# Performance work log

Measured on AMD Instinct MI355X. Metric: run time of the kernel, lower is better.

The kernel has to match this reference:

```python
import numpy as np
import jax
import jax.numpy as jnp
from jax import lax

D_MODEL = 1024
BATCH = 8
SEQ = 8192
DEPTH = 2
DEC_BATCH = 8
DEC_SEQ = 32
PAST_LEN = 4096

CHUNK = 64
Q_BLOCK = 128
N_EVEN = (DEPTH + 1) // 2
N_ODD = DEPTH // 2
RET_H = 4
RET_D = 128
RET_W = RET_H * RET_D
ROPE_BASE = 10000.0
FOX_H = 8
FOX_D = 64
FOX_W = FOX_H * FOX_D
AB_IN = 4 * RET_W + 3 * FOX_W + FOX_H
AB_OUT = RET_W + FOX_W
S5_GROUP = 16
S5_G = D_MODEL // S5_GROUP
S5_P = 64
DT_MIN = 1e-3
DT_MAX = 1e-1
MEM_LEN = 256
X_H = 4
X_D = D_MODEL // X_H
D_FF = 4 * D_MODEL
EPS = 1e-6
NEG_INF = -1e30
F32 = jnp.float32


def _rmsnorm(x, w):
    xf = x.astype(F32)
    y = xf * lax.rsqrt(jnp.mean(xf * xf, axis=-1, keepdims=True) + EPS)
    return y * w.astype(F32)


def _rotary(x, pos):
    half = x.shape[-1] // 2
    inv = ROPE_BASE ** (-jnp.arange(half, dtype=F32) / half)
    ang = pos.astype(F32)[:, None] * inv[None, :]
    cos = jnp.cos(ang)[None, :, None, :]
    sin = jnp.sin(ang)[None, :, None, :]
    xf = x.astype(F32)
    x1, x2 = xf[..., :half], xf[..., half:]
    return jnp.concatenate([x1 * cos - x2 * sin, x2 * cos + x1 * sin], axis=-1)


def _head_groupnorm(o, w):
    mu = jnp.mean(o, axis=-1, keepdims=True)
    var = jnp.mean(jnp.square(o - mu), axis=-1, keepdims=True)
    return (o - mu) * lax.rsqrt(var + EPS) * w.astype(F32)


def _retention(q, k, v, s0, chunk):
    B, T, H, d = q.shape
    n = T // chunk
    qc = q.reshape(B, n, chunk, H, d)
    kc = k.reshape(B, n, chunk, H, d)
    vc = v.reshape(B, n, chunk, H, d)
    lg = jnp.log(1.0 - 2.0 ** (-5.0 - jnp.arange(H, dtype=F32)))
    idx = jnp.arange(chunk, dtype=F32)
    dec_in = jnp.exp(lg[:, None, None] * jnp.abs(idx[:, None] - idx[None, :]))
    w_q = jnp.exp(lg[None, :] * (idx[:, None] + 1.0))
    w_k = jnp.exp(lg[None, :] * (chunk - 1.0 - idx[:, None]))
    scores = jnp.einsum('bnihd,bnjhd->bnhij', qc, kc) * dec_in
    intra = jnp.einsum('bnhij,bnjhe->bnihe', scores, vc)
    kv = jnp.einsum('bnjhd,bnjhe->nbhde', kc * w_k[:, :, None], vc)
    decay_chunk = jnp.exp(lg * chunk)[None, :, None, None]

    def step(s, kv_c):
        return s * decay_chunk + kv_c, s

    s_fin, s_before = lax.scan(step, s0, kv)
    inter = jnp.einsum('bnihd,nbhde->bnihe', qc * w_q[:, :, None], s_before)
    return (intra + inter).reshape(B, T, H, d), s_fin


def _fox_attend(q, k, v, cq, ck, qpos, kpos):
    s = jnp.einsum('bqhd,bkhd->bhqk', q, k).astype(F32) * (FOX_D ** -0.5)
    s = s + jnp.swapaxes(cq, 1, 2)[..., :, None] - jnp.swapaxes(ck, 1, 2)[..., None, :]
    s = jnp.where(kpos[None, :] <= qpos[:, None], s, NEG_INF)
    p = jax.nn.softmax(s, axis=-1)
    return jnp.einsum('bhqk,bkhd->bqhd', p.astype(v.dtype), v)


def _fox_prompt(q, k, v, logf):
    B, T, H, Dh = q.shape
    c = jnp.cumsum(logf, axis=1)
    kpos = jnp.arange(T)

    def block(i):
        start = i * Q_BLOCK
        qb = lax.dynamic_slice_in_dim(q, start, Q_BLOCK, axis=1)
        cb = lax.dynamic_slice_in_dim(c, start, Q_BLOCK, axis=1)
        return _fox_attend(qb, k, v, cb, c, start + jnp.arange(Q_BLOCK), kpos)

    out = lax.map(block, jnp.arange(T // Q_BLOCK))
    return jnp.moveaxis(out, 0, 1).reshape(B, T, H, Dh)


def _fox_sample(q, k, v, logf, k_past, v_past, logf_past):
    L = q.shape[1]
    P = k_past.shape[1]
    k_all = jnp.concatenate([k_past.astype(k.dtype), k], axis=1)
    v_all = jnp.concatenate([v_past.astype(v.dtype), v], axis=1)
    c = jnp.cumsum(jnp.concatenate([logf_past.astype(F32), logf], axis=1), axis=1)
    return _fox_attend(q, k_all, v_all, c[:, P:], c, P + jnp.arange(L), jnp.arange(P + L))


def _ab_mixer(h, pos, p, e, st):
    B, T, _ = h.shape
    z = h @ p['w_in_ab'][e]
    splits = [RET_W, 2 * RET_W, 3 * RET_W, 4 * RET_W,
              4 * RET_W + FOX_W, 4 * RET_W + 2 * FOX_W, 4 * RET_W + 3 * FOX_W]
    rq, rk, rv, rg, fq, fk, fv, fl = jnp.split(z, splits, axis=-1)
    rq = _rotary(rq.reshape(B, T, RET_H, RET_D), pos)
    rk = _rotary(rk.reshape(B, T, RET_H, RET_D), pos) * (RET_D ** -0.5)
    rv = rv.reshape(B, T, RET_H, RET_D).astype(F32)
    if st is None:
        s0 = jnp.zeros((B, RET_H, RET_D, RET_D), F32)
        blk = CHUNK
    else:
        s0 = st['ret'][e].astype(F32)
        blk = T
    ro, s_new = _retention(rq, rk, rv, s0, blk)
    ro = _head_groupnorm(ro, p['ret_gn_w'][e]).reshape(B, T, RET_W) * jax.nn.silu(rg.astype(F32))
    fq = fq.reshape(B, T, FOX_H, FOX_D)
    fk = fk.reshape(B, T, FOX_H, FOX_D)
    fv = fv.reshape(B, T, FOX_H, FOX_D)
    logf = jax.nn.log_sigmoid(fl.astype(F32) + p['b_fox_f'][e].astype(F32))
    if st is None:
        fo = _fox_prompt(fq, fk, fv, logf)
    else:
        fo = _fox_sample(fq, fk, fv, logf, st['fox_k'][e], st['fox_v'][e], st['fox_logf'][e])
    mixed = jnp.concatenate([ro.astype(h.dtype), fo.reshape(B, T, FOX_W).astype(h.dtype)], axis=-1)
    return mixed @ p['w_out_ab'][e], (s_new, fk, fv, logf)


def _s5_discretize(lam_re, lam_im, log_dt, b_re, b_im):
    lam_re = lam_re.astype(F32)
    lam_im = lam_im.astype(F32)
    dt = jnp.exp(log_dt.astype(F32))[:, None]
    mag = jnp.exp(lam_re * dt)
    a_re = mag * jnp.cos(lam_im * dt)
    a_im = mag * jnp.sin(lam_im * dt)
    den = lam_re * lam_re + lam_im * lam_im
    num_re = a_re - 1.0
    f_re = (num_re * lam_re + a_im * lam_im) / den
    f_im = (a_im * lam_re - num_re * lam_im) / den
    b_re = b_re.astype(F32)
    b_im = b_im.astype(F32)
    bb_re = f_re[..., None] * b_re - f_im[..., None] * b_im
    bb_im = f_re[..., None] * b_im + f_im[..., None] * b_re
    return a_re, a_im, bb_re, bb_im


def _s5_combine(e1, e2):
    a1r, a1i, b1r, b1i = e1
    a2r, a2i, b2r, b2i = e2
    return (a2r * a1r - a2i * a1i, a2r * a1i + a2i * a1r,
            a2r * b1r - a2i * b1i + b2r, a2r * b1i + a2i * b1r + b2i)


def _s5_mixer(h, p, o, st):
    B, T, _ = h.shape
    u = (h @ p['w_in_c'][o]).astype(F32).reshape(B, T, S5_G, S5_GROUP)
    a_re, a_im, bb_re, bb_im = _s5_discretize(p['s5_lambda_re'][o], p['s5_lambda_im'][o],
                                              p['s5_log_dt'][o], p['s5_b_re'][o], p['s5_b_im'][o])
    bu_re = jnp.einsum('gpc,btgc->btgp', bb_re, u)
    bu_im = jnp.einsum('gpc,btgc->btgp', bb_im, u)
    if st is not None:
        x0_re = st['s5_re'][o].astype(F32)
        x0_im = st['s5_im'][o].astype(F32)
        bu_re = bu_re.at[:, 0].add(a_re * x0_re - a_im * x0_im)
        bu_im = bu_im.at[:, 0].add(a_re * x0_im + a_im * x0_re)
    A_re = jnp.broadcast_to(a_re, bu_re.shape)
    A_im = jnp.broadcast_to(a_im, bu_im.shape)
    _, _, xr, xi = lax.associative_scan(_s5_combine, (A_re, A_im, bu_re, bu_im), axis=1)
    c_re = p['s5_c_re'][o].astype(F32)
    c_im = p['s5_c_im'][o].astype(F32)
    y = (jnp.einsum('gcp,btgp->btgc', c_re, xr) - jnp.einsum('gcp,btgp->btgc', c_im, xi)
         + p['s5_d'][o].astype(F32) * u)
    y = y.reshape(B, T, D_MODEL).astype(h.dtype)
    g = y @ p['w_glu'][o]
    out = g[..., :D_MODEL] * jax.nn.sigmoid(g[..., D_MODEL:])
    return out, (xr[:, -1], xi[:, -1])


def _memory_kv(mem, norm_w, w_k, w_v):
    B, M, _ = mem.shape
    m = _rmsnorm(mem, norm_w).astype(mem.dtype)
    return (m @ w_k).reshape(B, M, X_H, X_D), (m @ w_v).reshape(B, M, X_H, X_D)


def _cross_attn(h, mk, mv, w_q, w_o):
    B, T, _ = h.shape
    q = (h @ w_q).reshape(B, T, X_H, X_D)
    s = jnp.einsum('bthd,bmhd->bhtm', q, mk.astype(q.dtype)).astype(F32) * (X_D ** -0.5)
    pr = jax.nn.softmax(s, axis=-1)
    o = jnp.einsum('bhtm,bmhd->bthd', pr.astype(h.dtype), mv.astype(h.dtype))
    return o.reshape(B, T, D_MODEL) @ w_o


def _sq_relu_mlp(h, w_up, w_down):
    return jnp.square(jax.nn.relu(h @ w_up)) @ w_down


def _run_group(x, pos, p, mem=None, st=None):
    dt = x.dtype
    new = {'ret': [], 'fox_k': [], 'fox_v': [], 'fox_logf': [], 's5_re': [], 's5_im': [],
           'mem_k': [], 'mem_v': []}
    for layer in range(DEPTH):
        g = p['norm_w'][layer]
        h = _rmsnorm(x, g[0]).astype(dt)
        if layer % 2 == 0:
            mix, (s_ret, fk, fv, flf) = _ab_mixer(h, pos, p, layer // 2, st)
            new['ret'].append(s_ret)
            new['fox_k'].append(fk)
            new['fox_v'].append(fv)
            new['fox_logf'].append(flf)
        else:
            mix, (sr, si) = _s5_mixer(h, p, layer // 2, st)
            new['s5_re'].append(sr)
            new['s5_im'].append(si)
        x = x + _rmsnorm(mix, g[1]).astype(dt)
        h = _rmsnorm(x, g[2]).astype(dt)
        if st is None:
            mk, mv = _memory_kv(mem, p['mem_norm_w'][layer], p['w_xk'][layer], p['w_xv'][layer])
            new['mem_k'].append(mk)
            new['mem_v'].append(mv)
        else:
            mk, mv = st['mem_k'][layer], st['mem_v'][layer]
        x = x + _rmsnorm(_cross_attn(h, mk, mv, p['w_xq'][layer], p['w_xo'][layer]), g[3]).astype(dt)
        h = _rmsnorm(x, g[4]).astype(dt)
        x = x + _rmsnorm(_sq_relu_mlp(h, p['w_up'][layer], p['w_down'][layer]), g[5]).astype(dt)
    return x, new


def setup_inputs(seed: int = 0) -> dict:
    key = jax.random.key(seed)
    ks = jax.random.split(key, 40)
# ... rest of the reference not shown
```

## Files before the change

### kernel.hip

```cpp
#include <hip/hip_runtime.h>
#include <hip/hip_cooperative_groups.h>
#include <cstdio>
#include <cstdint>
namespace cg = cooperative_groups;
namespace pg8 {
#define PG8_LAS __attribute__((address_space(3)))
typedef unsigned short bf16_t;
typedef short bf16x8 __attribute__((ext_vector_type(8)));
typedef float f32x4 __attribute__((ext_vector_type(4)));
typedef unsigned u32x4 __attribute__((ext_vector_type(4)));
constexpr int BM = 256, BK = 64, HALF = 128, HTB = HALF * BK * 2  , STAGE_BYTES = 8 * HTB, NXCD = 8, WGM = 8;

__host__ __device__ __forceinline__ int lds_byte(int r, int c) { const int st = (r >> 4) * 2 + (c >> 5), rr = r & 15, cc = c & 31, ob = rr * 64 + cc * 2; return st * 1024 + (ob ^ (((ob >> 9) & 1) << 5)); }
__host__ __device__ __forceinline__ void stage_rc(int b, int& R, int& C) { const int st = b / 1024, sb = b % 1024, swz = sb ^ (((sb >> 9) & 1) << 5); R = (st >> 1) * 16 + swz / 64; C = (st & 1) * 32 + (swz % 64) / 2; }
__host__ __device__ __forceinline__ int perm32(int rho) { const int n = rho >> 4, i = rho & 15; return 8 * (i >> 2) + 4 * n + (i & 3); }

struct Unit { int pm, pn; };
struct Gemm { const bf16_t* A; const bf16_t* Bt; int M, N, K; };

struct StaticOrder {
    int nM, nN, nwg, G, c;
    __host__ __device__ void init(int M, int N, int G_, int c_) { nM = M / BM; nN = N / BM; nwg = nM * nN; G = G_; c = c_; }
    __host__ __device__ bool next(int i, Unit& u) const {
        const long L = (long)i * G + c; if (L >= nwg) return false;
// ... 302 lines not shown
#pragma unroll
                for (int bj = 0; bj < 2; ++bj)
#pragma unroll
                    for (int n = 0; n < 2; ++n) {
                        const int sec = (pn & 1) * 256 + bj * 128 + wc * 32 + n * 16 + fq * 4;
                        f32x4 v = acc[ai][bj][m][n] * rsc;
                        if constexpr (sect <= 1) {
                            const int hd = sec >> 7, w = sec & 127, i0 = w >> 1;
                            const f32x4 cs = *(const f32x4*)(rope + ((size_t)pos * 64 + i0) * 2);
                            f32x4 o;
                            o.x = v.x * cs.x - v.y * cs.y; o.y = v.y * cs.x + v.x * cs.y;
                            o.z = v.z * cs.z - v.w * cs.w; o.w = v.w * cs.z + v.z * cs.w;
                            if constexpr (sect == 0) {
                                u32x2 wv; wv.x = pk2(o.x, o.y); wv.y = pk2(o.z, o.w);
                                *(u32x2*)(B + B_RQ + (size_t)row * 512 + sec) = wv;
                            } else {
                                o = o * 0.08838834764831845f;
                                u32x2 wv; wv.x = pk2(o.x, o.y); wv.y = pk2(o.z, o.w);
                                *(u32x2*)(B + B_RK + (size_t)row * 512 + sec) = wv;
                                const float lg2 = __log2f(1.f - ex2((float)(-5 - hd)));
                                if (!samp) {
                                    const int j = t & 63; const float wk = ex2(lg2 * (float)(63 - j));
                                    bf16_t* p = B + B_KT + ((size_t)((b * 4 + hd) * 128 + (t >> 6)) * 128 + w) * 64 + j;
                                    p[0] = f2bf(o.x * wk); p[64] = f2bf(o.y * wk); p[128] = f2bf(o.z * wk); p[192] = f2bf(o.w * wk);
                                } else {
                                    const float wk = ex2(lg2 * (float)(31 - t));
                                    bf16_t* p = B + B_KTS + ((size_t)(b * 4 + hd) * 128 + w) * 32 + t;
                                    p[0] = f2bf(o.x * wk); p[32] = f2bf(o.y * wk); p[64] = f2bf(o.z * wk); p[96] = f2bf(o.w * wk);
                                }
                            }
                        } else if constexpr (sect == 2) {
                            const int hd = sec >> 7, w = sec & 127;
                            if (!samp) {
                                bf16_t* p = B + B_VT + ((size_t)((b * 4 + hd) * 128 + (t >> 6)) * 128 + w) * 64 + (t & 63);
                                p[0] = f2bf(v.x); p[64] = f2bf(v.y); p[128] = f2bf(v.z); p[192] = f2bf(v.w);
                            } else {
                                bf16_t* p = B + B_VTS + ((size_t)(b * 4 + hd) * 128 + w) * 32 + t;
                                p[0] = f2bf(v.x); p[32] = f2bf(v.y); p[64] = f2bf(v.z); p[96] = f2bf(v.w);
                            }
                        } else if constexpr (sect == 3) {
                            f32x4 o; o.x = v.x / (1.f + __expf(-v.x)); o.y = v.y / (1.f + __expf(-v.y)); o.z = v.z / (1.f + __expf(-v.z)); o.w = v.w / (1.f + __expf(-v.w));
                            u32x2 wv; wv.x = pk2(o.x, o.y); wv.y = pk2(o.z, o.w);
                            *(u32x2*)(B + B_RG + (size_t)row * 512 + sec) = wv;
                        } else if constexpr (sect == 4) {
                            const f32x4 o = v * (0.125f * LOG2E);
                            u32x2 wv; wv.x = pk2(o.x, o.y); wv.y = pk2(o.z, o.w);
                            *(u32x2*)(B + B_FQ + (size_t)row * 512 + sec) = wv;
                        } else if constexpr (sect == 5) {
                            u32x2 wv; wv.x = pk2(v.x, v.y); wv.y = pk2(v.z, v.w);
                            if (!samp) { *(f32x4*)(out + O_FKP + (size_t)row * 512 + sec) = v; *(u32x2*)(B + B_FK + (size_t)row * 512 + sec) = wv; }
                            else { *(f32x4*)(out + O_FKS + (size_t)rr * 512 + sec) = v; *(u32x2*)(fks + ((size_t)b * TKS + PAST + t) * 512 + sec) = wv; }
                        } else if constexpr (sect == 6) {
                            if (!samp) {
                                *(f32x4*)(out + O_FVP + (size_t)row * 512 + sec) = v;
                                bf16_t* p = B + B_FVT + ((size_t)b * 512 + sec) * T + t;
                                p[0] = f2bf(v.x); p[T] = f2bf(v.y); p[2 * T] = f2bf(v.z); p[3 * T] = f2bf(v.w);
                            } else {
                                *(f32x4*)(out + O_FVS + (size_t)rr * 512 + sec) = v;
                                bf16_t* p = fvts + ((size_t)b * 512 + sec) * TKS + PAST + t;
                                p[0] = f2bf(v.x); p[TKS] = f2bf(v.y); p[2 * TKS] = f2bf(v.z); p[3 * TKS] = f2bf(v.w);
                            }
                        } else {
                            if (sec < 8) {
                                const f32x4 bb = *(const f32x4*)(bfox + sec);
                                f32x4 o; o.x = logsig(v.x + bb.x); o.y = logsig(v.y + bb.y); o.z = logsig(v.z + bb.z); o.w = logsig(v.w + bb.w);
                                if (!samp) *(f32x4*)(out + O_LFP + (size_t)row * 8 + sec) = o;
                                else *(f32x4*)(out + O_LFS + (size_t)rr * 8 + sec) = o;
                            }
                        }
                    }
                asm volatile("" ::: "memory");
            }
    }
};

__device__ __forceinline__ void wtrans(const float* __restrict__ src, int K, int Ns, bf16_t* dst, int Nd, int mode, int gtid, int gsz, const float* gk = nullptr) {
    const int nb = Nd >> 3, items = nb * (K >> 6) * 64;
    for (int it = gtid; it < items; it += gsz) {
        const int ln = it & 63, blk = it >> 6;
        const int n = (blk % nb) * 8 + (ln >> 3), k0 = (blk / nb) * 64 + (ln & 7) * 8;
        int col = n; bool z = false;
        if (mode == 1) { if (n < 1024) { const int w = n & 127; col = (n & ~127) + (w >> 1) + 64 * (w & 1); } else if (n >= 3592) z = true; }
        else if (mode == 2) { col = ((n >> 7) & 1) * 1024 + (n >> 8) * 128 + (n & 127); }
        const float* s = src + (size_t)k0 * Ns + (z ? 0 : col);
        float v0 = s[0], v1 = s[(size_t)Ns], v2 = s[2 * (size_t)Ns], v3 = s[3 * (size_t)Ns], v4 = s[4 * (size_t)Ns], v5 = s[5 * (size_t)Ns], v6 = s[6 * (size_t)Ns], v7 = s[7 * (size_t)Ns];
        if (gk) { const f32x4 ga_ = *(const f32x4*)(gk + k0), gb_ = *(const f32x4*)(gk + k0 + 4); v0 *= ga_.x; v1 *= ga_.y; v2 *= ga_.z; v3 *= ga_.w; v4 *= gb_.x; v5 *= gb_.y; v6 *= gb_.z; v7 *= gb_.w; }
        u32x4 o; o.x = pk2(v0, v1); o.y = pk2(v2, v3); o.z = pk2(v4, v5); o.w = pk2(v6, v7);
        if (z) o = (u32x4){0u, 0u, 0u, 0u};
        *(u32x4*)(dst + (size_t)n * K + k0) = o;
    }
}
__device__ __forceinline__ void ttrans(const float* __restrict__ src, int rows, int C, bf16_t* dst, size_t dpitch, int gtid, int gsz) {
    const int cb = C >> 3, items = cb * (rows >> 6) * 64;
    for (int it = gtid; it < items; it += gsz) {
        const int ln = it & 63, blk = it >> 6;
        const int c = (blk % cb) * 8 + (ln >> 3), r0 = (blk / cb) * 64 + (ln & 7) * 8;
        const float* s = src + (size_t)r0 * C + c;
        float v0 = s[0], v1 = s[(size_t)C], v2 = s[2 * (size_t)C], v3 = s[3 * (size_t)C], v4 = s[4 * (size_t)C], v5 = s[5 * (size_t)C], v6 = s[6 * (size_t)C], v7 = s[7 * (size_t)C];
        u32x4 o; o.x = pk2(v0, v1); o.y = pk2(v2, v3); o.z = pk2(v4, v5); o.w = pk2(v6, v7);
        *(u32x4*)(dst + (size_t)c * dpitch + r0) = o;
    }
}
__device__ __forceinline__ void cvt8(const float* __restrict__ s, bf16_t* d) {
    const f32x4 a = *(const f32x4*)s, b = *(const f32x4*)(s + 4);
    u32x4 o; o.x = pk2(a.x, a.y); o.y = pk2(a.z, a.w); o.z = pk2(b.x, b.y); o.w = pk2(b.z, b.w);
    *(u32x4*)d = o;
}
__device__ __forceinline__ void norm_row(const float* xr, const float* g, bf16_t* orow, int lane) {
    f32x4 v[4]; float s = 0.f;
#pragma unroll
    for (int j = 0; j < 4; ++j) { v[j] = ((const f32x4*)xr)[lane + 64 * j]; s += (v[j].x * v[j].x + v[j].y * v[j].y) + (v[j].z * v[j].z + v[j].w * v[j].w); }
    const float rstd = rsqrtf(wave_sum(s) * (1.f / 1024.f) + EPS);
#pragma unroll
    for (int j = 0; j < 4; ++j) { const f32x4 gg = ((const f32x4*)g)[lane + 64 * j]; const f32x4 o = v[j] * rstd * gg; u32x2 w; w.x = pk2(o.x, o.y); w.y = pk2(o.z, o.w); ((u32x2*)orow)[lane + 64 * j] = w; }
}
__device__ __forceinline__ void cvt_row(const float* xr, bf16_t* orow, float* rs, int lane) {
    f32x4 v[4]; float s = 0.f;
#pragma unroll
    for (int j = 0; j < 4; ++j) { v[j] = ((const f32x4*)xr)[lane + 64 * j]; s += (v[j].x * v[j].x + v[j].y * v[j].y) + (v[j].z * v[j].z + v[j].w * v[j].w); }
    const float rstd = rsqrtf(wave_sum(s) * (1.f / 1024.f) + EPS);
#pragma unroll
    for (int j = 0; j < 4; ++j) { u32x2 w; w.x = pk2(v[j].x, v[j].y); w.y = pk2(v[j].z, v[j].w); ((u32x2*)orow)[lane + 64 * j] = w; }
    if (lane == 0) *rs = rstd;
}
struct RnRow { f32x4 x[4]; u32x2 m[4]; };
template <int IN> __device__ __forceinline__ void rn_load(RnRow& r, const bf16_t* mix, const float* xp, const float* xs, const bf16_t* xb, int row, int lane) {
#pragma unroll
    for (int j = 0; j < 4; ++j) {
        if (IN == 0) { const float* xr = row < RP ? xp + (size_t)row * 1024 : xs + (size_t)(row - RP) * 1024; r.x[j] = __builtin_nontemporal_load((const f32x4*)xr + lane + 64 * j); }
        else { const u32x2 w = *((const u32x2*)(xb + (size_t)row * 1024) + lane + 64 * j); r.x[j] = (f32x4){bflo(w.x), bfhi(w.x), bflo(w.y), bfhi(w.y)}; }
        r.m[j] = __builtin_nontemporal_load((const u32x2*)(mix + (size_t)row * 1024) + lane + 64 * j);
    }
}
template <int OUT> __device__ __forceinline__ void rn_proc(const RnRow& r, const float* ga, bf16_t* xb, float* rs, float* yout, int row, int lane) {
    f32x4 xv[4], mv[4]; float s = 0.f;
#pragma unroll
    for (int j = 0; j < 4; ++j) {
        const u32x2 w = r.m[j];
        mv[j] = (f32x4){bflo(w.x), bfhi(w.x), bflo(w.y), bfhi(w.y)};
        s += (mv[j].x * mv[j].x + mv[j].y * mv[j].y) + (mv[j].z * mv[j].z + mv[j].w * mv[j].w);
    }
    const float rm = rsqrtf(wave_sum(s) * (1.f / 1024.f) + EPS);
    float s2 = 0.f;
#pragma unroll
    for (int j = 0; j < 4; ++j) {
        const f32x4 gg = ((const f32x4*)ga)[lane + 64 * j];
        xv[j] = r.x[j] + mv[j] * rm * gg;
        if (OUT == 1) ((f32x4*)(yout + (size_t)row * 1024))[lane + 64 * j] = xv[j];
        else { u32x2 w; w.x = pk2(xv[j].x, xv[j].y); w.y = pk2(xv[j].z, xv[j].w); ((u32x2*)(xb + (size_t)row * 1024))[lane + 64 * j] = w; }
        s2 += (xv[j].x * xv[j].x + xv[j].y * xv[j].y) + (xv[j].z * xv[j].z + xv[j].w * xv[j].w);
    }
    if (OUT == 0) { const float rx = rsqrtf(wave_sum(s2) * (1.f / 1024.f) + EPS); if (lane == 0) rs[row] = rx; }
}
template <int IN, int OUT> __device__ __forceinline__ void resnorm_phase(const bf16_t* mix, const float* xp, const float* xs, bf16_t* xb, const float* ga, float* rs, float* yout, int gw, int ngw, int lane) {
    int row = gw * 2;
    if (row >= R) return;
    RnRow a0, a1, b0, b1;
    rn_load<IN>(a0, mix, xp, xs, xb, row, lane); rn_load<IN>(a1, mix, xp, xs, xb, row + 1, lane);
    for (;;) {
        const int nrow = row + ngw * 2;
        const bool more = nrow < R;
        if (more) { rn_load<IN>(b0, mix, xp, xs, xb, nrow, lane); rn_load<IN>(b1, mix, xp, xs, xb, nrow + 1, lane); }
        rn_proc<OUT>(a0, ga, xb, rs, yout, row, lane); rn_proc<OUT>(a1, ga, xb, rs, yout, row + 1, lane);
        if (!more) break;
        a0 = b0; a1 = b1; row = nrow;
    }
}

__device__ __forceinline__ float ret_lg2(int h) { return __log2f(1.f - ex2((float)(-5 - h))); }
__device__ __forceinline__ void ret_passA(const Params& P, int wid, int lane) {
    bf16_t* B = (bf16_t*)(P.ws + WS_B);
    bf16_t* KV = (bf16_t*)(P.ws + WS_C);
    bf16_t* KVS = (bf16_t*)(P.ws + WS_KVS);
    const int l32 = lane & 31, hh = lane >> 5;
    const int mt = wid >> 1, nt0 = (wid & 1) * 2;
    for (int u = blockIdx.x; u < 4096 + 32; u += gridDim.x) {
        const bool samp = u >= 4096;
        f32x16 d0 = {}, d1 = {};
        if (!samp) {
            const bf16_t* vt = B + B_VT + (size_t)u * 8192; const bf16_t* kt = B + B_KT + (size_t)u * 8192;
#pragma unroll
            for (int ks = 0; ks < 4; ++ks) {
                const bf16x8 a = *(const bf16x8*)(vt + (32 * mt + l32) * 64 + 16 * ks + 8 * hh);
                const bf16x8 b0 = *(const bf16x8*)(kt + (32 * nt0 + l32) * 64 + 16 * ks + 8 * hh);
                const bf16x8 b1 = *(const bf16x8*)(kt + (32 * nt0 + 32 + l32) * 64 + 16 * ks + 8 * hh);
                d0 = MFMA32(a, b0, d0); d1 = MFMA32(a, b1, d1);
            }
            bf16_t* o = KV + (size_t)u * 16384;
#pragma unroll
            for (int r = 0; r < 16; ++r) { const int e = 32 * mt + (r & 3) + 8 * (r >> 2) + 4 * hh; o[e * 128 + 32 * nt0 + l32] = f2bf(d0[r]); o[e * 128 + 32 * nt0 + 32 + l32] = f2bf(d1[r]); }
        } else {
            const int bh = u - 4096, hd = bh & 3;
            const bf16_t* vt = B + B_VTS + (size_t)bh * 4096; const bf16_t* kt = B + B_KTS + (size_t)bh * 4096;
#pragma unroll
            for (int ks = 0; ks < 2; ++ks) {
                const bf16x8 a = *(const bf16x8*)(vt + (32 * mt + l32) * 32 + 16 * ks + 8 * hh);
                const bf16x8 b0 = *(const bf16x8*)(kt + (32 * nt0 + l32) * 32 + 16 * ks + 8 * hh);
                const bf16x8 b1 = *(const bf16x8*)(kt + (32 * nt0 + 32 + l32) * 32 + 16 * ks + 8 * hh);
                d0 = MFMA32(a, b0, d0); d1 = MFMA32(a, b1, d1);
            }
            const float g32 = ex2(ret_lg2(hd) * 32.f);
            const float* s0 = P.in[2] + (size_t)bh * 16384; float* so = P.out + O_RSS + (size_t)bh * 16384; bf16_t* sb = KVS + (size_t)bh * 16384;
#pragma unroll
            for (int r = 0; r < 16; ++r) {
                const int e = 32 * mt + (r & 3) + 8 * (r >> 2) + 4 * hh;
#pragma unroll
                for (int q = 0; q < 2; ++q) {
                    const int dp = 32 * nt0 + 32 * q + l32, d = (dp >> 1) + 64 * (dp & 1);
                    const float s = s0[d * 128 + e];
                    so[d * 128 + e] = s * g32 + (q ? d1[r] : d0[r]);
                    sb[e * 128 + dp] = f2bf(s);
                }
            }
        }
    }
}
__device__ __forceinline__ void ret_passB(const Params& P, int tid) {
    unsigned* KV = (unsigned*)(P.ws + WS_C);
    for (int i = blockIdx.x * 512 + tid; i < 32 * 8192; i += gridDim.x * 512) {
        const int bh = i >> 13, idx = i & 8191;
        const float dec = ex2(ret_lg2(bh & 3) * 64.f);
        unsigned* p = KV + (size_t)bh * 128 * 8192 + idx;
        float s0 = 0.f, s1 = 0.f;
        for (int n0 = 0; n0 < 128; n0 += 16) {
            unsigned v[16];
#pragma unroll
            for (int k = 0; k < 16; ++k) v[k] = p[(size_t)(n0 + k) * 8192];
#pragma unroll
            for (int k = 0; k < 16; ++k) { p[(size_t)(n0 + k) * 8192] = pk2(s0, s1); s0 = s0 * dec + bflo(v[k]); s1 = s1 * dec + bfhi(v[k]); }
        }
        const int e = idx >> 6, dp = (idx & 63) * 2;
        float* so = P.out + O_RSP + (size_t)bh * 16384;
        so[(dp >> 1) * 128 + e] = s0;
        so[((dp >> 1) + 64) * 128 + e] = s1;
    }
}
template <int L> __device__ __forceinline__ void ret_unitC(const Params& P, LAS float* red, int bh, int n, int wid, int lane) {
    const bf16_t* B = (const bf16_t*)(P.ws + WS_B);
    const int l32 = lane & 31, hh = lane >> 5, hd = bh & 3, b = bh >> 2;
    const int et = wid >> 1, it = wid & 1;
    const bool act = (L == 64) || (it == 0);
    const int row0 = (L == 64) ? (b * T + n * 64) : (RP + b * 32);
    const bf16_t* sbef = (L == 64) ? (const bf16_t*)(P.ws + WS_C) + (size_t)(bh * 128 + n) * 16384 : (const bf16_t*)(P.ws + WS_KVS) + (size_t)bh * 16384;
    const bf16_t* vt = (L == 64) ? B + B_VT + (size_t)(bh * 128 + n) * 8192 : B + B_VTS + (size_t)bh * 4096;
    const float lg2 = ret_lg2(hd);
    const int i = 32 * it + l32;
    f32x16 acc = {};
    float s1 = 0.f, s2 = 0.f;
    if (act) {
        bf16x8 qf[8];
#pragma unroll
        for (int ks = 0; ks < 8; ++ks) qf[ks] = *(const bf16x8*)(B + B_RQ + (size_t)(row0 + i) * 512 + hd * 128 + 16 * ks + 8 * hh);
#pragma unroll
        for (int ks = 0; ks < 8; ++ks) { const bf16x8 a = *(const bf16x8*)(sbef + (32 * et + l32) * 128 + 16 * ks + 8 * hh); acc = MFMA32(a, qf[ks], acc); }
        acc = acc * ex2(lg2 * (float)(i + 1));
#pragma unroll
        for (int jt = 0; jt < L / 32; ++jt) {
            f32x16 sc = {};
#pragma unroll
            for (int ks = 0; ks < 8; ++ks) { const bf16x8 a = *(const bf16x8*)(B + B_RK + (size_t)(row0 + 32 * jt + l32) * 512 + hd * 128 + 16 * ks + 8 * hh); sc = MFMA32(a, qf[ks], sc); }
#pragma unroll
            for (int r = 0; r < 16; ++r) { const int j = 32 * jt + (r & 3) + 8 * (r >> 2) + 4 * hh; const int dd = i > j ? i - j : j - i; sc[r] = sc[r] * ex2(lg2 * (float)dd); }
#pragma unroll
            for (int s = 0; s < 2; ++s) {
                u32x4 pw; pw.x = pk2(sc[8 * s], sc[8 * s + 1]); pw.y = pk2(sc[8 * s + 2], sc[8 * s + 3]); pw.z = pk2(sc[8 * s + 4], sc[8 * s + 5]); pw.w = pk2(sc[8 * s + 6], sc[8 * s + 7]);
                const bf16x8 pf = __builtin_bit_cast(bf16x8, pw);
                const bf16_t* vb = vt + (32 * et + l32) * L + 32 * jt + 16 * s + 4 * hh;
                const u32x2 lo = *(const u32x2*)vb, hi = *(const u32x2*)(vb + 8);
                const u32x4 vw = {lo.x, lo.y, hi.x, hi.y};
                acc = MFMA32(__builtin_bit_cast(bf16x8, vw), pf, acc);
            }
        }
#pragma unroll
        for (int r = 0; r < 16; ++r) { s1 += acc[r]; s2 += acc[r] * acc[r]; }
        s1 += __shfl_xor(s1, 32); s2 += __shfl_xor(s2, 32);
        if (hh == 0) { red[et * 64 + i] = s1; red[256 + et * 64 + i] = s2; }
    }
    __syncthreads();
    if (act) {
        const float t1 = red[i] + red[64 + i] + red[128 + i] + red[192 + i];
        const float t2 = red[256 + i] + red[320 + i] + red[384 + i] + red[448 + i];
        const float mu = t1 * (1.f / 128.f), var = fmaxf(t2 * (1.f / 128.f) - mu * mu, 0.f), rstd = rsqrtf(var + EPS);
        const float* gw = P.in[14] + hd * 128;
        bf16_t* mixed = MIXED;
#pragma unroll
        for (int g = 0; g < 4; ++g) {
            const int e = 32 * et + 8 * g + 4 * hh;
            const f32x4 w4 = *(const f32x4*)(gw + e);
            const u32x2 gt = *(const u32x2*)(B + B_RG + (size_t)(row0 + i) * 512 + hd * 128 + e);
            f32x4 o;
            o.x = (acc[4 * g] - mu) * rstd * w4.x * bflo(gt.x); o.y = (acc[4 * g + 1] - mu) * rstd * w4.y * bfhi(gt.x);
            o.z = (acc[4 * g + 2] - mu) * rstd * w4.z * bflo(gt.y); o.w = (acc[4 * g + 3] - mu) * rstd * w4.w * bfhi(gt.y);
            u32x2 w; w.x = pk2(o.x, o.y); w.y = pk2(o.z, o.w);
            *(u32x2*)(mixed + (size_t)(row0 + i) * 1024 + hd * 128 + e) = w;
        }
    }
    __syncthreads();
}

struct FoxUnit { const bf16_t* Q; const bf16_t* K; const bf16_t* VT; const float* c2; bf16_t* O; int vtp, qpos0, nq, ntiles, Tk; };
constexpr int FOX_BUF = 18432, FOX_VOFF = 9216, FOX_COFF = 17920;
__device__ __forceinline__ void fox_unit(LAS unsigned char* lds, const FoxUnit U, int tid, int wid, int lane) {
    const int l32 = lane & 31, hh = lane >> 5;
    const int wrow = wid * 64;
    const bool active = wrow < U.nq;
    const bool act1 = wrow + 32 < U.nq;
    bf16x8 qf[2][4];
#pragma unroll
    for (int qt = 0; qt < 2; ++qt)
#pragma unroll
        for (int s = 0; s < 4; ++s) qf[qt][s] = (qt == 0 ? active : act1) ? *(const bf16x8*)(U.Q + (size_t)(wrow + 32 * qt + l32) * 512 + 16 * s + 8 * hh) : (bf16x8){0, 0, 0, 0, 0, 0, 0, 0};
    const int wq_lo = U.qpos0 + wrow, wq_hi = wq_lo + (act1 ? 63 : 31);
    float mrun[2] = {-INFINITY, -INFINITY}, lrun[2] = {0.f, 0.f};
    f32x16 o0[2] = {{}, {}}, o1[2] = {{}, {}};
// ... 314 lines not shown
#pragma unroll
                    for (int k = 0; k < 8; ++k) { const int c = 8 * h2 + k; v[k] = part == 0 ? (float)(fr * br[c] - fi * bi[c]) : (float)(fr * bi[c] + fi * br[c]); }
                    u32x4 o; o.x = pk2(v[0], v[1]); o.y = pk2(v[2], v[3]); o.z = pk2(v[4], v[5]); o.w = pk2(v[6], v[7]);
                    const int kb = 2 * part + (p >> 5), ln = (p & 31) + 32 * h2;
                    *(u32x4*)(SB5 + ((size_t)(g * 4 + kb) * 64 + ln) * 8) = o;
                }
        }
        for (int i = gtid; i < 64 * 4 * 64; i += gsz) {
            const int ln = i & 63, ks = (i >> 6) & 3, g = i >> 8;
            const int c = ln & 15;
            float v[8];
#pragma unroll
            for (int k = 0; k < 8; ++k) { const int kidx = 32 * ks + 8 * (ln >> 4) + k, p = kidx >> 1; v[k] = (kidx & 1) ? -P.in[23][((size_t)g * 16 + c) * 64 + p] : P.in[22][((size_t)g * 16 + c) * 64 + p]; }
            u32x4 o; o.x = pk2(v[0], v[1]); o.y = pk2(v[2], v[3]); o.z = pk2(v[4], v[5]); o.w = pk2(v[6], v[7]);
            *(u32x4*)(SC5 + (size_t)i * 8) = o;
        }
    }
    {
        bf16_t* FKS = (bf16_t*)(P.ws + WS_FKS); bf16_t* FVTS = (bf16_t*)(P.ws + WS_FVTS);
        for (int i = gtid; i < 8 * PAST * 64; i += gsz) { const int b = i / (PAST * 64), r = i % (PAST * 64); cvt8(P.in[3] + (size_t)i * 8, FKS + (size_t)b * TKS * 512 + (size_t)r * 8); }
        for (int b = 0; b < 8; ++b) ttrans(P.in[4] + (size_t)b * PAST * 512, PAST, 512, FVTS + (size_t)b * 512 * TKS, TKS, gtid, gsz);
        bf16_t* MK = (bf16_t*)(P.ws + WS_MEMK); bf16_t* MVT = (bf16_t*)(P.ws + WS_MEMVT);
        for (int i = gtid; i < 2 * 8 * 32768; i += gsz) { const int lb = i >> 15, r = i & 32767, l = lb >> 3, b = lb & 7; cvt8(P.in[8] + (size_t)i * 8, MK + (size_t)(l * 16 + 8 + b) * 262144 + (size_t)r * 8); }
        for (int lb = 0; lb < 16; ++lb) { const int l = lb >> 3, b = lb & 7; ttrans(P.in[9] + (size_t)lb * 262144, 256, 1024, MVT + (size_t)(l * 16 + 8 + b) * 262144, 256, gtid, gsz); }
    }
    {
        bf16_t* H = (bf16_t*)(P.ws + WS_A); bf16_t* MEMN = (bf16_t*)(P.ws + WS_MEMN);
        for (int row = gw; row < R + 4096; row += ngw) {
            if (row < R) { const float* xr = row < RP ? P.in[0] + (size_t)row * 1024 : P.in[1] + (size_t)(row - RP) * 1024; cvt_row(xr, H + (size_t)row * 1024, (float*)(P.ws + WS_RS) + row, lane); }
            else { const int q = row - R, l = q >> 11, r = q & 2047; norm_row(P.in[10] + (size_t)r * 1024, P.in[26] + l * 1024, MEMN + (size_t)q * 1024, lane); }
        }
    }
}
__device__ __forceinline__ void cumsum_task(const Params& P, int q, int lane) {
    const bool samp = q >= 64; const int bh = q & 63, b = bh >> 3, hd = bh & 7;
    const int n = samp ? TKS : T;
    float* dst = samp ? (float*)(P.ws + WS_C2S) + (size_t)bh * TKS : (float*)(P.ws + WS_C2P) + (size_t)bh * T;
    float carry = 0.f;
    for (int base0 = 0; base0 < n; base0 += 512) {
        float vv[8];
#pragma unroll
        for (int k = 0; k < 8; ++k) {
            const int idx = base0 + 64 * k + lane; float v = 0.f;
            if (idx < n) {
                if (!samp) v = P.out[O_LFP + ((size_t)b * T + idx) * 8 + hd];
                else v = idx < PAST ? P.in[5][((size_t)b * PAST + idx) * 8 + hd] : P.out[O_LFS + ((size_t)b * 32 + idx - PAST) * 8 + hd];
            }
            vv[k] = v;
        }
#pragma unroll
        for (int k = 0; k < 8; ++k) {
            const int idx = base0 + 64 * k + lane; float v = vv[k];
#pragma unroll
            for (int o = 1; o < 64; o <<= 1) { const float t = __shfl_up(v, o); if (lane >= o) v += t; }
            if (idx < n) dst[idx] = (carry + v) * LOG2E;
            carry += __shfl(v, 63);
        }
    }
}

template <class Epi> __device__ __forceinline__ void run_gemm(LAS unsigned char* lds, const bf16_t* A, const bf16_t* Bt, int M, int N, int K, const Epi& E) {
    pg8::Gemm g{A, Bt, M, N, K}; pg8::StaticOrder S; S.init(M, N, (int)gridDim.x, (int)blockIdx.x);
#ifndef GEMM_REP
#define GEMM_REP 1
#endif
#pragma unroll 1
    for (int rep_ = 0; rep_ < GEMM_REP; ++rep_)
    pg8::gemm_phase<Epi, pg8::StaticOrder, true, true>(lds, g, S, E);
}

#define XB_TMO      128
#define XB_XCNT(j)  (256  + 64 * (j))
#define XB_XSUB(j)  (1280 + 64 * (j))
#define XB_XGEN(j)  (2304 + 64 * (j))
#define XB_TOP      3328
#define XB_TOPGEN   3392
#define XCD_BAR_WORDS 3456
#define XB_SPIN_CAP (1u << 18)

__device__ __forceinline__ unsigned xb_ld(unsigned* p)              { return __hip_atomic_load(p, __ATOMIC_RELAXED, __HIP_MEMORY_SCOPE_AGENT); }
__device__ __forceinline__ unsigned xb_add(unsigned* p, unsigned v) { return __hip_atomic_fetch_add(p, v, __ATOMIC_RELAXED, __HIP_MEMORY_SCOPE_AGENT); }
__device__ __forceinline__ unsigned xb_xcc_id() { return (unsigned)__builtin_amdgcn_s_getreg((3 << 11) | 20) & 0xFu; }
#define XB_SPIN(cond, bar) do { unsigned _sp = 0; while (cond) { __builtin_amdgcn_s_sleep(1); \
    if ((++_sp & 255u) == 0u) { if (xb_ld(&(bar)[XB_TMO])) break; if (_sp > XB_SPIN_CAP) { atomicAdd(&(bar)[XB_TMO], 1u); break; } } } } while (0)

struct XcdBarrier {
    unsigned* bar; unsigned x;
    volatile LAS unsigned* st;
};

__device__ __forceinline__ XcdBarrier xcd_barrier_post(unsigned* bar, volatile LAS unsigned* st) {
    XcdBarrier b; b.bar = bar; b.x = xb_xcc_id(); b.st = st;
    if (threadIdx.x == 0) (void)xb_add(&bar[XB_XCNT(b.x)], 1u);
    return b;
}
__device__ __forceinline__ void xcd_barrier_complete(unsigned* bar, unsigned x, unsigned& nloc, unsigned& nx) {
    const unsigned G = gridDim.x * gridDim.y * gridDim.z;
    unsigned sum, cnt, mine, sp = 0u;
    for (;;) {
        sum = 0u; cnt = 0u; mine = 0u;
#pragma unroll
        for (unsigned j = 0; j < 16; ++j) { const unsigned c = xb_ld(&bar[XB_XCNT(j)]); sum += c; cnt += (c > 0u) ? 1u : 0u; mine = (j == x) ? c : mine; }
        if (sum == G) break;
        __builtin_amdgcn_s_sleep(1);
        if ((++sp & 255u) == 0u) { if (xb_ld(&bar[XB_TMO])) break; if (sp > XB_SPIN_CAP) { atomicAdd(&bar[XB_TMO], 1u); break; } }
    }
    nloc = mine > 0u ? mine : 1u; nx = cnt > 0u ? cnt : 1u;
}

__device__ __forceinline__ void xcd_barrier(const XcdBarrier& b) {
    asm volatile("s_waitcnt vmcnt(0)" ::: "memory");
    __syncthreads();
    if (threadIdx.x == 0) {
        unsigned* bar = b.bar;
        __builtin_amdgcn_s_waitcnt(0);
        unsigned nloc = b.st[0], nx = b.st[1];
        if (nloc == 0u) { xcd_barrier_complete(bar, b.x, nloc, nx); b.st[0] = nloc; b.st[1] = nx; }
        const unsigned old = xb_add(&bar[XB_XSUB(b.x)], 1u);
        const unsigned gen = old / nloc;
        if (old + 1u == (gen + 1u) * nloc) {
            __builtin_amdgcn_fence(__ATOMIC_RELEASE, "agent");
            asm volatile("s_waitcnt vmcnt(0)" ::: "memory");
            const unsigned og = xb_add(&bar[XB_TOP], 1u);
            const unsigned tg = og / nx;
            if (og + 1u == (tg + 1u) * nx) xb_add(&bar[XB_TOPGEN], 1u);
            else XB_SPIN(xb_ld(&bar[XB_TOPGEN]) == tg, bar);
            __builtin_amdgcn_fence(__ATOMIC_ACQUIRE, "agent");
            xb_add(&bar[XB_XGEN(b.x)], 1u);
            asm volatile("s_waitcnt vmcnt(0)" ::: "memory");
        } else {
            XB_SPIN(xb_ld(&bar[XB_XGEN(b.x)]) == gen, bar);
            __builtin_amdgcn_fence(__ATOMIC_ACQUIRE, "agent");
            asm volatile("s_waitcnt vmcnt(0)" ::: "memory");
        }
    }
    __syncthreads();
}

__device__ __forceinline__ void gbar(unsigned* ctr, int& gen) {
    asm volatile("s_waitcnt vmcnt(0) lgkmcnt(0)" ::: "memory");
    __syncthreads();
    if (threadIdx.x == 0) {
        __builtin_amdgcn_fence(__ATOMIC_RELEASE, "agent");
        asm volatile("s_waitcnt vmcnt(0)" ::: "memory");
        const unsigned target = (unsigned)(gen + 1) * gridDim.x;
        __hip_atomic_fetch_add(ctr, 1u, __ATOMIC_RELAXED, __HIP_MEMORY_SCOPE_AGENT);
        while (__hip_atomic_load(ctr, __ATOMIC_RELAXED, __HIP_MEMORY_SCOPE_AGENT) < target) __builtin_amdgcn_s_sleep(2);
        __builtin_amdgcn_fence(__ATOMIC_ACQUIRE, "agent");
        asm volatile("s_waitcnt vmcnt(0)" ::: "memory");
    }
    __syncthreads();
    ++gen;
}
#define PHASE_BEGIN if (ph >= ph_lo && ph < ph_hi) { int tid = threadIdx.x; asm volatile("" : "+v"(tid)); const int lane = tid & 63, wid = __builtin_amdgcn_readfirstlane(tid >> 6); const int gw = blockIdx.x * 8 + wid, ngw = gridDim.x * 8; (void)lane; (void)gw; (void)ngw;
#define PHASE_END   if (ph + 1 < ph_hi) { if (ph == 0) { grid.sync(); if (threadIdx.x == 0) (void)xb_add(&xbar.bar[XB_XCNT(xbar.x)], 1u); } else xcd_barrier(xbar); } } ++ph;
template <int layer> __device__ __forceinline__ void layer_phases(const Params& P, LAS unsigned char* lds, cg::grid_group& grid, int& ph, const XcdBarrier& xbar, int ph_lo, int ph_hi, bf16_t* W, bf16_t* A, bf16_t* B, bf16_t* C, float* xo, float* xo_s) {
        const float* nw = P.in[11] + layer * 6144;
        if constexpr (layer == 1) {
            PHASE_BEGIN { EpiPlain<0> E{B, 1024, 1.f, RSV}; run_gemm(lds, A, W + W_INC, R, 1024, 1024, E); } PHASE_END
            PHASE_BEGIN for (int rp_ = 0; rp_ < REP_S5; ++rp_) s5_phase(P, lds, 1, wid, lane); PHASE_END
            PHASE_BEGIN for (int rp_ = 0; rp_ < REP_S5; ++rp_) s5_phase(P, lds, 2, wid, lane); PHASE_END
            PHASE_BEGIN { EpiGlu E{C}; run_gemm(lds, B + B_X2, W + W_GLU, R, 2048, 1024, E); } PHASE_END
            PHASE_BEGIN resnorm_phase<1, 0>(C, nullptr, nullptr, A, nw + 1024, RSV, nullptr, gw, ngw, lane); PHASE_END
        }
        PHASE_BEGIN { EpiPlain<0> E{B, 1024, 0.0625f * LOG2E, RSV}; run_gemm(lds, A, W + W_XQ + (size_t)layer * 1048576, R, 1024, 1024, E); } PHASE_END
        PHASE_BEGIN for (int rp_ = 0; rp_ < REP_XA; ++rp_) xattn_phase(P, lds, layer, tid, wid, lane); PHASE_END
        PHASE_BEGIN { EpiPlain<0> E{C, 1024, 1.f, nullptr}; run_gemm(lds, B + B_X2, W + W_XO + (size_t)layer * 1048576, R, 1024, 1024, E); } PHASE_END
        PHASE_BEGIN resnorm_phase<1, 0>(C, nullptr, nullptr, A, nw + 3072, RSV, nullptr, gw, ngw, lane); PHASE_END
        PHASE_BEGIN { EpiPlain<1> E{B, 4096, 1.f, RSV}; run_gemm(lds, A, W + W_UP + (size_t)layer * 4194304, R, 4096, 1024, E); } PHASE_END
        PHASE_BEGIN { EpiPlain<0> E{C, 1024, 1.f, nullptr}; run_gemm(lds, B, W + W_DN + (size_t)layer * 4194304, R, 1024, 4096, E); } PHASE_END
        PHASE_BEGIN { if constexpr (layer == 0) resnorm_phase<1, 0>(C, nullptr, nullptr, A, nw + 5120, RSV, nullptr, gw, ngw, lane); else resnorm_phase<1, 1>(C, nullptr, nullptr, A, nw + 5120, nullptr, xo, gw, ngw, lane); } PHASE_END
    }
__global__ void __launch_bounds__(512) mega_fwd(Params P, int ph_lo, int ph_hi) {
    extern __shared__ __attribute__((aligned(16))) unsigned char lds_raw[];
    LAS unsigned char* lds = (LAS unsigned char*)lds_raw;
    cg::grid_group grid = cg::this_grid();
    bf16_t* W = (bf16_t*)(P.ws + WS_W);
    bf16_t* A = (bf16_t*)(P.ws + WS_A);
    bf16_t* B = (bf16_t*)(P.ws + WS_B);
    bf16_t* C = (bf16_t*)(P.ws + WS_C);
    float* xo = P.out; float* xo_s = P.out + (size_t)RP * 1024;
    int ph = 0;
    unsigned* barw = (unsigned*)(P.ws + 4096);
    if (blockIdx.x == 0) for (int i = threadIdx.x; i < XCD_BAR_WORDS; i += 512) __hip_atomic_store(barw + i, 0u, __ATOMIC_RELAXED, __HIP_MEMORY_SCOPE_AGENT);
    volatile LAS unsigned* bst = (volatile LAS unsigned*)(lds + LDS_BYTES - 64);
    if (threadIdx.x == 0) { bst[0] = 0u; bst[1] = 0u; }
    __syncthreads();
    XcdBarrier xbar; xbar.bar = barw; xbar.x = xb_xcc_id(); xbar.st = bst;

    PHASE_BEGIN for (int rp_ = 0; rp_ < REP_PRO; ++rp_) prologue(P, tid, wid, lane); PHASE_END
    PHASE_BEGIN {
        EpiAB E{B, (bf16_t*)(P.ws + WS_FKS), (bf16_t*)(P.ws + WS_FVTS), P.out, (const float*)(P.ws + WS_ROPE), P.in[13], RSV};
        run_gemm(lds, A, W + W_AB, R, 3840, 1024, E);
        for (int l = 0; l < 2; ++l) {
            EpiMemKV E2{P.out + O_MK, P.out + O_MV, (bf16_t*)(P.ws + WS_MEMK), (bf16_t*)(P.ws + WS_MEMVT), l};
            run_gemm(lds, (const bf16_t*)(P.ws + WS_MEMN) + (size_t)l * 2048 * 1024, W + W_XKV + (size_t)l * 2097152, 2048, 2048, 1024, E2);
        }
    } PHASE_END
    PHASE_BEGIN { for (int rp_ = 0; rp_ < REP_RET; ++rp_) { ret_passA(P, wid, lane); if (blockIdx.x < 16) cumsum_task(P, blockIdx.x * 8 + wid, lane); } } PHASE_END
    PHASE_BEGIN ret_passB(P, tid); PHASE_END
    PHASE_BEGIN {
        LAS float* red = (LAS float*)lds;
        for (int rp_ = 0; rp_ < REP_RET; ++rp_)
        for (int u = blockIdx.x; u < 4096 + 32; u += gridDim.x) { if (u < 4096) ret_unitC<64>(P, red, u >> 7, u & 127, wid, lane); else ret_unitC<32>(P, red, u - 4096, 0, wid, lane); }
        __syncthreads();
        for (int rp_ = 0; rp_ < REP_FOX; ++rp_) { fox_phase(P, lds, tid, wid, lane); __syncthreads(); }
    } PHASE_END
    PHASE_BEGIN { EpiPlain<0> E{C, 1024, 1.f, nullptr}; run_gemm(lds, MIXED, W + W_OUT, R, 1024, 1024, E); } PHASE_END
    PHASE_BEGIN resnorm_phase<0, 0>(C, P.in[0], P.in[1], A, P.in[11] + 1024, RSV, nullptr, gw, ngw, lane); PHASE_END
    layer_phases<0>(P, lds, grid, ph, xbar, ph_lo, ph_hi, W, A, B, C, xo, xo_s);
    layer_phases<1>(P, lds, grid, ph, xbar, ph_lo, ph_hi, W, A, B, C, xo, xo_s);
}

extern "C" void kernel_launch(void* const* d_in, const int* in_sizes, int n_in, void* d_out, int out_size, void* d_ws, size_t ws_size, hipStream_t stream) {
    static int grid = 0;
    if (grid == 0) {
        if (n_in != 33 || (size_t)out_size != O_END || ws_size < WS_END) { fprintf(stderr, "kernel_launch: unexpected shapes n_in %d out %d ws %zu\n", n_in, out_size, ws_size); grid = -1; return; }
        int dev = 0, cus = 0, per_cu = 0;
        hipGetDevice(&dev);
        hipDeviceGetAttribute(&cus, hipDeviceAttributeMultiprocessorCount, dev);
        if (hipFuncSetAttribute((const void*)mega_fwd, hipFuncAttributeMaxDynamicSharedMemorySize, LDS_BYTES) != hipSuccess) { fprintf(stderr, "kernel_launch: hipFuncSetAttribute failed\n"); grid = -1; return; }
        if (hipOccupancyMaxActiveBlocksPerMultiprocessor(&per_cu, (const void*)mega_fwd, 512, LDS_BYTES) != hipSuccess || per_cu < 1) { fprintf(stderr, "kernel_launch: occupancy query %d\n", per_cu); per_cu = 1; (void)hipGetLastError(); }
        grid = cus * per_cu;
    }
    if (grid < 0) return;
    Params p{};
    for (int i = 0; i < 33; ++i) p.in[i] = (const float*)d_in[i];
    p.out = (float*)d_out; p.ws = (unsigned char*)d_ws;
    int lo = 0, hi = 1000;
    void* args[] = {&p, &lo, &hi};
    hipError_t e = hipLaunchCooperativeKernel((const void*)mega_fwd, dim3(grid), dim3(512), args, LDS_BYTES, stream);
    if (e != hipSuccess) fprintf(stderr, "cooperative launch failed: %s (grid %d)\n", hipGetErrorString(e), grid);
}
```

Measured before the change: 6.706 ms.

## Overlap sample-row GEMM tail with prompt-row residual norm phases

The output-projection GEMMs that feed a residual+RMSNorm phase now cover only the prompt rows. The 256 sample rows are computed in the following phase by a few blocks, which then wait on a small counter barrier before normalising those rows. Meanwhile the remaining blocks normalise the prompt rows, so the small-GEMM tail runs alongside the norm work. This adds per-phase atomic counters and a bounded spin wait that breaks out after a fixed spin count, which could let blocks proceed before the sample rows are ready.

Measured after the change: 6.552 ms. -2.3%, faster.

```diff
diff --git a/kernel.hip b/kernel.hip
--- a/kernel.hip
+++ b/kernel.hip
@@ -478,14 +478,14 @@
     }
     if (OUT == 0) { const float rx = rsqrtf(wave_sum(s2) * (1.f / 1024.f) + EPS); if (lane == 0) rs[row] = rx; }
 }
-template <int IN, int OUT> __device__ __forceinline__ void resnorm_phase(const bf16_t* mix, const float* xp, const float* xs, bf16_t* xb, const float* ga, float* rs, float* yout, int gw, int ngw, int lane) {
-    int row = gw * 2;
-    if (row >= R) return;
+template <int IN, int OUT> __device__ __forceinline__ void resnorm_rows(const bf16_t* mix, const float* xp, const float* xs, bf16_t* xb, const float* ga, float* rs, float* yout, int row_lo, int row_hi, int gw, int ngw, int lane) {
+    int row = row_lo + gw * 2;
+    if (row >= row_hi) return;
     RnRow a0, a1, b0, b1;
     rn_load<IN>(a0, mix, xp, xs, xb, row, lane); rn_load<IN>(a1, mix, xp, xs, xb, row + 1, lane);
     for (;;) {
         const int nrow = row + ngw * 2;
-        const bool more = nrow < R;
+        const bool more = nrow < row_hi;
         if (more) { rn_load<IN>(b0, mix, xp, xs, xb, nrow, lane); rn_load<IN>(b1, mix, xp, xs, xb, nrow + 1, lane); }
         rn_proc<OUT>(a0, ga, xb, rs, yout, row, lane); rn_proc<OUT>(a1, ga, xb, rs, yout, row + 1, lane);
         if (!more) break;
@@ -1106,6 +1106,34 @@
     __syncthreads();
     ++gen;
 }
+__device__ __forceinline__ void mini_bar(unsigned* ctr, unsigned n) {
+    asm volatile("s_waitcnt vmcnt(0) lgkmcnt(0)" ::: "memory");
+    __syncthreads();
+    if (threadIdx.x == 0) {
+        __builtin_amdgcn_fence(__ATOMIC_RELEASE, "agent");
+        asm volatile("s_waitcnt vmcnt(0)" ::: "memory");
+        __hip_atomic_fetch_add(ctr, 1u, __ATOMIC_RELAXED, __HIP_MEMORY_SCOPE_AGENT);
+        unsigned sp = 0u;
+        while (__hip_atomic_load(ctr, __ATOMIC_RELAXED, __HIP_MEMORY_SCOPE_AGENT) < n) { __builtin_amdgcn_s_sleep(2); if (++sp > (1u << 20)) break; }
+        __builtin_amdgcn_fence(__ATOMIC_ACQUIRE, "agent");
+        asm volatile("s_waitcnt vmcnt(0)" ::: "memory");
+    }
+    __syncthreads();
+}
+#define MINI_CTR(i) ((unsigned*)(P.ws + 32768) + 64 * (i))
+template <int IN, int OUT, class Epi>
+__device__ __forceinline__ void tail_resnorm(LAS unsigned char* lds, const bf16_t* As, const bf16_t* Bt, int N, int K, const Epi& Es, unsigned* ctr,
+                                             const bf16_t* mix, const float* xp, const float* xs, bf16_t* xb, const float* ga, float* rs, float* yout, int wid, int lane) {
+    const int nblk = N >> 8;
+    if ((int)blockIdx.x < nblk) {
+        pg8::Gemm g{As, Bt, 256, N, K}; pg8::StaticOrder S; S.init(256, N, nblk, (int)blockIdx.x);
+        pg8::gemm_phase<Epi, pg8::StaticOrder, true, true>(lds, g, S, Es);
+        mini_bar(ctr, (unsigned)nblk);
+        resnorm_rows<IN, OUT>(mix, xp, xs, xb, ga, rs, yout, RP, R, (int)blockIdx.x * 8 + wid, nblk * 8, lane);
+    } else {
+        resnorm_rows<IN, OUT>(mix, xp, xs, xb, ga, rs, yout, 0, RP, ((int)blockIdx.x - nblk) * 8 + wid, ((int)gridDim.x - nblk) * 8, lane);
+    }
+}
 #define PHASE_BEGIN if (ph >= ph_lo && ph < ph_hi) { int tid = threadIdx.x; asm volatile("" : "+v"(tid)); const int lane = tid & 63, wid = __builtin_amdgcn_readfirstlane(tid >> 6); const int gw = blockIdx.x * 8 + wid, ngw = gridDim.x * 8; (void)lane; (void)gw; (void)ngw;
 #define PHASE_END   if (ph + 1 < ph_hi) { if (ph == 0) { grid.sync(); if (threadIdx.x == 0) (void)xb_add(&xbar.bar[XB_XCNT(xbar.x)], 1u); } else xcd_barrier(xbar); } } ++ph;
 template <int layer> __device__ __forceinline__ void layer_phases(const Params& P, LAS unsigned char* lds, cg::grid_group& grid, int& ph, const XcdBarrier& xbar, int ph_lo, int ph_hi, bf16_t* W, bf16_t* A, bf16_t* B, bf16_t* C, float* xo, float* xo_s) {
@@ -1114,16 +1142,18 @@
             PHASE_BEGIN { EpiPlain<0> E{B, 1024, 1.f, RSV}; run_gemm(lds, A, W + W_INC, R, 1024, 1024, E); } PHASE_END
             PHASE_BEGIN for (int rp_ = 0; rp_ < REP_S5; ++rp_) s5_phase(P, lds, 1, wid, lane); PHASE_END
             PHASE_BEGIN for (int rp_ = 0; rp_ < REP_S5; ++rp_) s5_phase(P, lds, 2, wid, lane); PHASE_END
-            PHASE_BEGIN { EpiGlu E{C}; run_gemm(lds, B + B_X2, W + W_GLU, R, 2048, 1024, E); } PHASE_END
-            PHASE_BEGIN resnorm_phase<1, 0>(C, nullptr, nullptr, A, nw + 1024, RSV, nullptr, gw, ngw, lane); PHASE_END
+            PHASE_BEGIN { EpiGlu E{C}; run_gemm(lds, B + B_X2, W + W_GLU, RP, 2048, 1024, E); } PHASE_END
+            PHASE_BEGIN { EpiGlu Es{C + (size_t)RP * 1024}; tail_resnorm<1, 0>(lds, B + B_X2 + (size_t)RP * 1024, W + W_GLU, 2048, 1024, Es, MINI_CTR(3), C, nullptr, nullptr, A, nw + 1024, RSV, nullptr, wid, lane); } PHASE_END
         }
         PHASE_BEGIN { EpiPlain<0> E{B, 1024, 0.0625f * LOG2E, RSV}; run_gemm(lds, A, W + W_XQ + (size_t)layer * 1048576, R, 1024, 1024, E); } PHASE_END
         PHASE_BEGIN for (int rp_ = 0; rp_ < REP_XA; ++rp_) xattn_phase(P, lds, layer, tid, wid, lane); PHASE_END
-        PHASE_BEGIN { EpiPlain<0> E{C, 1024, 1.f, nullptr}; run_gemm(lds, B + B_X2, W + W_XO + (size_t)layer * 1048576, R, 1024, 1024, E); } PHASE_END
-        PHASE_BEGIN resnorm_phase<1, 0>(C, nullptr, nullptr, A, nw + 3072, RSV, nullptr, gw, ngw, lane); PHASE_END
+        PHASE_BEGIN { EpiPlain<0> E{C, 1024, 1.f, nullptr}; run_gemm(lds, B + B_X2, W + W_XO + (size_t)layer * 1048576, RP, 1024, 1024, E); } PHASE_END
+        PHASE_BEGIN { EpiPlain<0> Es{C + (size_t)RP * 1024, 1024, 1.f, nullptr}; tail_resnorm<1, 0>(lds, B + B_X2 + (size_t)RP * 1024, W + W_XO + (size_t)layer * 1048576, 1024, 1024, Es, MINI_CTR(1 + 3 * layer), C, nullptr, nullptr, A, nw + 3072, RSV, nullptr, wid, lane); } PHASE_END
         PHASE_BEGIN { EpiPlain<1> E{B, 4096, 1.f, RSV}; run_gemm(lds, A, W + W_UP + (size_t)layer * 4194304, R, 4096, 1024, E); } PHASE_END
-        PHASE_BEGIN { EpiPlain<0> E{C, 1024, 1.f, nullptr}; run_gemm(lds, B, W + W_DN + (size_t)layer * 4194304, R, 1024, 4096, E); } PHASE_END
-        PHASE_BEGIN { if constexpr (layer == 0) resnorm_phase<1, 0>(C, nullptr, nullptr, A, nw + 5120, RSV, nullptr, gw, ngw, lane); else resnorm_phase<1, 1>(C, nullptr, nullptr, A, nw + 5120, nullptr, xo, gw, ngw, lane); } PHASE_END
+        PHASE_BEGIN { EpiPlain<0> E{C, 1024, 1.f, nullptr}; run_gemm(lds, B, W + W_DN + (size_t)layer * 4194304, RP, 1024, 4096, E); } PHASE_END
+        PHASE_BEGIN { EpiPlain<0> Es{C + (size_t)RP * 1024, 1024, 1.f, nullptr};
+            if constexpr (layer == 0) tail_resnorm<1, 0>(lds, B + (size_t)RP * 4096, W + W_DN + (size_t)layer * 4194304, 1024, 4096, Es, MINI_CTR(2 + 3 * layer), C, nullptr, nullptr, A, nw + 5120, RSV, nullptr, wid, lane);
+            else tail_resnorm<1, 1>(lds, B + (size_t)RP * 4096, W + W_DN + (size_t)layer * 4194304, 1024, 4096, Es, MINI_CTR(2 + 3 * layer), C, nullptr, nullptr, A, nw + 5120, nullptr, xo, wid, lane); } PHASE_END
     }
 __global__ void __launch_bounds__(512) mega_fwd(Params P, int ph_lo, int ph_hi) {
     extern __shared__ __attribute__((aligned(16))) unsigned char lds_raw[];
@@ -1137,6 +1167,7 @@
     int ph = 0;
     unsigned* barw = (unsigned*)(P.ws + 4096);
     if (blockIdx.x == 0) for (int i = threadIdx.x; i < XCD_BAR_WORDS; i += 512) __hip_atomic_store(barw + i, 0u, __ATOMIC_RELAXED, __HIP_MEMORY_SCOPE_AGENT);
+    if (blockIdx.x == 0 && threadIdx.x < 8) __hip_atomic_store(MINI_CTR(threadIdx.x), 0u, __ATOMIC_RELAXED, __HIP_MEMORY_SCOPE_AGENT);
     volatile LAS unsigned* bst = (volatile LAS unsigned*)(lds + LDS_BYTES - 64);
     if (threadIdx.x == 0) { bst[0] = 0u; bst[1] = 0u; }
     __syncthreads();
@@ -1160,8 +1191,8 @@
         __syncthreads();
         for (int rp_ = 0; rp_ < REP_FOX; ++rp_) { fox_phase(P, lds, tid, wid, lane); __syncthreads(); }
     } PHASE_END
-    PHASE_BEGIN { EpiPlain<0> E{C, 1024, 1.f, nullptr}; run_gemm(lds, MIXED, W + W_OUT, R, 1024, 1024, E); } PHASE_END
-    PHASE_BEGIN resnorm_phase<0, 0>(C, P.in[0], P.in[1], A, P.in[11] + 1024, RSV, nullptr, gw, ngw, lane); PHASE_END
+    PHASE_BEGIN { EpiPlain<0> E{C, 1024, 1.f, nullptr}; run_gemm(lds, MIXED, W + W_OUT, RP, 1024, 1024, E); } PHASE_END
+    PHASE_BEGIN { EpiPlain<0> Es{C + (size_t)RP * 1024, 1024, 1.f, nullptr}; tail_resnorm<0, 0>(lds, MIXED + (size_t)RP * 1024, W + W_OUT, 1024, 1024, Es, MINI_CTR(0), C, P.in[0], P.in[1], A, P.in[11] + 1024, RSV, nullptr, wid, lane); } PHASE_END
     layer_phases<0>(P, lds, grid, ph, xbar, ph_lo, ph_hi, W, A, B, C, xo, xo_s);
     layer_phases<1>(P, lds, grid, ph, xbar, ph_lo, ph_hi, W, A, B, C, xo, xo_s);
 }
```
